# Performance work log

Hardware: AMD Instinct MI355X
Metric: run time of the kernel (lower is better)

## Reference

```python
"""Hybrid streaming-encoder residual block (one layer, post-norm DeepNorm).

Layer l (x: (BATCH, SEQ, D_MODEL)):
  x = LN1(alpha*x + 0.5*SwiGLU_1(x))                 # macaron first half-step FFN
  h = x
  P = h @ W_in                                        # single combined projection, columns split into head groups
  o_gla = GLA head group (4 heads, chunked gated linear attention, low-rank forget gate, per-head RMSNorm, swish output gate)
  o_dsa = DSA head group (8 heads, lightweight indexer -> top-k -> gather selected keys -> softmax attention, NoPE)
  x = LN2(alpha*x + concat(o_gla, o_dsa) @ W_out)     # one output projection
  x = LN3(alpha*x + 0.5*SwiGLU_2(x))                 # macaron second half-step FFN
All token mixing is chunk-causal with CHUNK = 64 (GLA is causal per frame; DSA
may read its own chunk and all earlier chunks).
Inputs: x (BATCH, SEQ, D_MODEL) float32 plus per-layer stacked weights (leading DEPTH axis).
Output: (BATCH, SEQ, D_MODEL).
"""
import jax, jax.numpy as jnp
from jax import lax
import numpy as np

D_MODEL = 1024
BATCH = 8
SEQ = 4096
DEPTH = 1

CHUNK = 64
Q_BLOCK = 128

MIX_WIDTH = D_MODEL
GLA_WIDTH = MIX_WIDTH // 2
DSA_WIDTH = MIX_WIDTH - GLA_WIDTH

GLA_HEADS = 4
GLA_DV = GLA_WIDTH // GLA_HEADS
GLA_DK = GLA_DV // 2
GLA_QK = GLA_HEADS * GLA_DK
GLA_LOWRANK = 16
GLA_TAU = 16.0

DSA_HEADS = 8
DSA_DH = DSA_WIDTH // DSA_HEADS
IDX_HEADS = 8
IDX_DIM = 64
TOPK_MAX = 256

D_FF = 2816

LN_EPS = 1e-5
RMS_EPS = 1e-6
DEEPNORM_ALPHA = (2.0 * DEPTH) ** 0.25
DEEPNORM_BETA = (8.0 * DEPTH) ** -0.25

IN_SPLITS = (GLA_QK, GLA_QK, GLA_WIDTH, GLA_WIDTH, GLA_LOWRANK,
             DSA_WIDTH, DSA_WIDTH, DSA_WIDTH, IDX_HEADS * IDX_DIM, IDX_DIM, IDX_HEADS)
IN_TOTAL = 2 * GLA_QK + 2 * GLA_WIDTH + GLA_LOWRANK + 3 * DSA_WIDTH + IDX_HEADS * IDX_DIM + IDX_DIM + IDX_HEADS


def layer_norm(x, g, b):
    xf = x.astype(jnp.float32)
    mu = jnp.mean(xf, axis=-1, keepdims=True)
    xc = xf - mu
    var = jnp.mean(xc * xc, axis=-1, keepdims=True)
    return (xc * lax.rsqrt(var + LN_EPS) * g + b).astype(x.dtype)


def swiglu_ffn(x, w_gu, w_down):
    gu = x @ w_gu
    g, u = jnp.split(gu, 2, axis=-1)
    return (jax.nn.silu(g) * u) @ w_down


def gla_chunked(q, k, v, log_a):
    """Gated linear attention, chunk form. q, k, log_a: (B,T,H,dk) f32; v: (B,T,H,dv) f32.
    S_t = diag(a_t) S_{t-1} + k_t^T v_t ;  o_t = q_t S_t."""
    B, T, H, dk = q.shape
    dv = v.shape[-1]
    n = T // CHUNK

    def to_chunks(t):
        return t.reshape(B, n, CHUNK, H, t.shape[-1]).transpose(1, 0, 3, 2, 4)

    qc, kc, vc, ac = to_chunks(q), to_chunks(k), to_chunks(v), to_chunks(log_a)
    causal = jnp.tril(jnp.ones((CHUNK, CHUNK), dtype=bool))

    def step(S, inp):
        qn, kn, vn, an = inp
        b = jnp.cumsum(an, axis=-2)
        b_last = b[:, :, -1:, :]
        diff = b[:, :, :, None, :] - b[:, :, None, :, :]
        diff = jnp.where(causal[None, None, :, :, None], diff, -jnp.inf)
        A = jnp.einsum('bhid,bhjd,bhijd->bhij', qn, kn, jnp.exp(diff))
        o = jnp.einsum('bhij,bhjv->bhiv', A, vn) + jnp.einsum('bhid,bhdv->bhiv', qn * jnp.exp(b), S)
        S_new = jnp.exp(b_last[:, :, 0, :])[..., None] * S + jnp.einsum(
            'bhjd,bhjv->bhdv', kn * jnp.exp(b_last - b), vn)
        return S_new, o

    S0 = jnp.zeros((B, H, dk, dv), jnp.float32)
    _, o = lax.scan(step, S0, (qc, kc, vc, ac))
    return o.transpose(1, 0, 3, 2, 4).reshape(B, T, H, dv)


def dsa_attention(q, k, v, q_idx, k_idx, w_idx):
    """Indexer-selected sparse attention.
    q,k,v: (B,T,H,Dh); q_idx: (B,T,Hi,Di); k_idx: (B,T,Di); w_idx: (B,T,Hi).
    I[t,s] = sum_h w[t,h] relu(q_idx[t,h].k_idx[s]) over chunk-causal admissible s;
    each query attends to its top-k keys, gathered."""
    B, T, H, Dh = q.shape
    topk = min(TOPK_MAX, T // 4)
    nb = T // Q_BLOCK
    key_chunk = jnp.arange(T) // CHUNK
    k_idx32 = k_idx.astype(jnp.float32)
    scale = Dh ** -0.5

    def to_blocks(t):
        return jnp.moveaxis(t.reshape((B, nb, Q_BLOCK) + t.shape[2:]), 1, 0)

    def gather_rows(table, idx):
        return jax.vmap(lambda tb, ib: tb[ib])(table, idx)

    def block(args):
        qb, qib, wb, start = args
        q_chunk = (start + jnp.arange(Q_BLOCK)) // CHUNK
        adm = key_chunk[None, :] <= q_chunk[:, None]
        s = jax.nn.relu(jnp.einsum('bqhd,bsd->bqhs', qib.astype(jnp.float32), k_idx32))
        score = jnp.einsum('bqh,bqhs->bqs', wb.astype(jnp.float32), s)
        score = jnp.where(adm[None], score, -jnp.inf)
        _, idx = lax.top_k(score, topk)
        valid = key_chunk[idx] <= q_chunk[None, :, None]
        kg = gather_rows(k, idx)
        vg = gather_rows(v, idx)
        logits = jnp.einsum('bqhd,bqkhd->bqhk', qb, kg).astype(jnp.float32) * scale
        logits = jnp.where(valid[:, :, None, :], logits, -jnp.inf)
        p = jax.nn.softmax(logits, axis=-1)
        return jnp.einsum('bqhk,bqkhd->bqhd', p.astype(vg.dtype), vg)

    starts = jnp.arange(nb) * Q_BLOCK
    out = lax.map(block, (to_blocks(q), to_blocks(q_idx), to_blocks(w_idx), starts))
    return jnp.moveaxis(out, 0, 1).reshape(B, T, H * Dh)


def hybrid_mixer(h, w_in, w_gla_a2, b_gla_a, gla_norm_g, w_out):
    B, T, _ = h.shape
    f32 = jnp.float32
    proj = h @ w_in
    offs = [int(o) for o in np.cumsum(IN_SPLITS)[:-1]]
    gq, gk, gv, gg, ga, dq, dk, dv, iq, ik, iw = jnp.split(proj, offs, axis=-1)

    q = gq.astype(f32).reshape(B, T, GLA_HEADS, GLA_DK) * (GLA_DK ** -0.5)
    k = gk.astype(f32).reshape(B, T, GLA_HEADS, GLA_DK)
    v = gv.astype(f32).reshape(B, T, GLA_HEADS, GLA_DV)
    log_a = (jax.nn.log_sigmoid((ga @ w_gla_a2 + b_gla_a).astype(f32)) / GLA_TAU).reshape(B, T, GLA_HEADS, GLA_DK)
    o = gla_chunked(q, k, v, log_a)
    o = o * lax.rsqrt(jnp.mean(o * o, axis=-1, keepdims=True) + RMS_EPS) * gla_norm_g.astype(f32)
    o_gla = (o.reshape(B, T, GLA_WIDTH) * jax.nn.silu(gg.astype(f32))).astype(h.dtype)

    o_dsa = dsa_attention(
        dq.reshape(B, T, DSA_HEADS, DSA_DH),
        dk.reshape(B, T, DSA_HEADS, DSA_DH),
        dv.reshape(B, T, DSA_HEADS, DSA_DH),
        iq.reshape(B, T, IDX_HEADS, IDX_DIM) * (IDX_DIM ** -0.5),
        ik,
        iw * (IDX_HEADS ** -0.5),
    ).astype(h.dtype)

    return jnp.concatenate([o_gla, o_dsa], axis=-1) @ w_out


def setup_inputs(seed: int = 0) -> dict:
    key = jax.random.key(seed)
    ks = jax.random.split(key, 17)
    nrm = lambda k, shape, fan_in, gain=1.0: jax.random.normal(k, shape, jnp.float32) * (gain * fan_in ** -0.5)
    return {
        "x": jax.random.normal(ks[0], (BATCH, SEQ, D_MODEL), jnp.float32),
        "w_in": nrm(ks[1], (DEPTH, D_MODEL, IN_TOTAL), D_MODEL),
        "w_gla_a2": nrm(ks[2], (DEPTH, GLA_LOWRANK, GLA_QK), GLA_LOWRANK),
        "b_gla_a": 0.1 * jax.random.normal(ks[3], (DEPTH, GLA_QK), jnp.float32),
        "gla_norm_g": 1.0 + 0.02 * jax.random.normal(ks[4], (DEPTH, GLA_DV), jnp.float32),
        "w_out": nrm(ks[5], (DEPTH, MIX_WIDTH, D_MODEL), MIX_WIDTH, DEEPNORM_BETA),
        "ffn1_w_gu": nrm(ks[6], (DEPTH, D_MODEL, 2 * D_FF), D_MODEL),
        "ffn1_w_down": nrm(ks[7], (DEPTH, D_FF, D_MODEL), D_FF, DEEPNORM_BETA),
        "ffn2_w_gu": nrm(ks[8], (DEPTH, D_MODEL, 2 * D_FF), D_MODEL),
        "ffn2_w_down": nrm(ks[9], (DEPTH, D_FF, D_MODEL), D_FF, DEEPNORM_BETA),
        "ln1_g": 1.0 + 0.02 * jax.random.normal(ks[10], (DEPTH, D_MODEL), jnp.float32),
        "ln1_b": 0.02 * jax.random.normal(ks[11], (DEPTH, D_MODEL), jnp.float32),
        "ln2_g": 1.0 + 0.02 * jax.random.normal(ks[12], (DEPTH, D_MODEL), jnp.float32),
        "ln2_b": 0.02 * jax.random.normal(ks[13], (DEPTH, D_MODEL), jnp.float32),
        "ln3_g": 1.0 + 0.02 * jax.random.normal(ks[14], (DEPTH, D_MODEL), jnp.float32),
        "ln3_b": 0.02 * jax.random.normal(ks[15], (DEPTH, D_MODEL), jnp.float32),
    }


def reference(x, w_in, w_gla_a2, b_gla_a, gla_norm_g, w_out, ffn1_w_gu, ffn1_w_down,
              ffn2_w_gu, ffn2_w_down, ln1_g, ln1_b, ln2_g, ln2_b, ln3_g, ln3_b):
    for l in range(DEPTH):
        x = layer_norm(DEEPNORM_ALPHA * x + 0.5 * swiglu_ffn(x, ffn1_w_gu[l], ffn1_w_down[l]), ln1_g[l], ln1_b[l])
        x = layer_norm(DEEPNORM_ALPHA * x + hybrid_mixer(x, w_in[l], w_gla_a2[l], b_gla_a[l], gla_norm_g[l], w_out[l]),
                       ln2_g[l], ln2_b[l])
        x = layer_norm(DEEPNORM_ALPHA * x + 0.5 * swiglu_ffn(x, ffn2_w_gu[l], ffn2_w_down[l]), ln3_g[l], ln3_b[l])
    return x
```

## Files before the change

kernel.hip:

```cpp
#include <hip/hip_runtime.h>
#include <hip/hip_cooperative_groups.h>
#include <cstdio>
#include <cstdint>
namespace cg = cooperative_groups;
namespace pg8 {
#define PG8_LAS __attribute__((address_space(3)))
typedef unsigned short bf16_t;
typedef short bf16x8 __attribute__((ext_vector_type(8)));
typedef float f32x4 __attribute__((ext_vector_type(4)));
typedef unsigned u32x4 __attribute__((ext_vector_type(4)));
constexpr int BM = 256, BK = 64, HALF = 128, HTB = HALF * BK * 2  , STAGE_BYTES = 8 * HTB, NXCD = 8, WGM = 8;

__host__ __device__ __forceinline__ int lds_byte(int r, int c) { const int st = (r >> 4) * 2 + (c >> 5), rr = r & 15, cc = c & 31, ob = rr * 64 + cc * 2; return st * 1024 + (ob ^ (((ob >> 9) & 1) << 5)); }
__host__ __device__ __forceinline__ void stage_rc(int b, int& R, int& C) { const int st = b / 1024, sb = b % 1024, swz = sb ^ (((sb >> 9) & 1) << 5); R = (st >> 1) * 16 + swz / 64; C = (st & 1) * 32 + (swz % 64) / 2; }
__host__ __device__ __forceinline__ int perm32(int rho) { const int n = rho >> 4, i = rho & 15; return 8 * (i >> 2) + 4 * n + (i & 3); }

struct Unit { int pm, pn; };
struct Gemm { const bf16_t* A; const bf16_t* Bt; int M, N, K; };

struct StaticOrder {
    int nM, nN, nwg, G, c;
    __host__ __device__ void init(int M, int N, int G_, int c_) { nM = M / BM; nN = N / BM; nwg = nM * nN; G = G_; c = c_; }
    __host__ __device__ bool next(int i, Unit& u) const {
        const long L = (long)i * G + c; if (L >= nwg) return false;
// ... 264 lines not shown
    float pre[8]; float run = 0.f;
#pragma unroll
    for (int t = 0; t < 8; ++t) { const float* ga = PM + (size_t)(row0 + seg * 8 + t) * 128 + 64; float z = bias;
#pragma unroll
        for (int r = 0; r < 16; ++r) z += ga[r] * wcol[r];
        const float ls = fminf(z, 0.f) - __logf(1.0f + __expf(-fabsf(z)));
        run += ls * (1.f / 16.f); pre[t] = run; }
    SEGT[seg * 64 + d] = run;
    __syncthreads();
    float off = 0.f;
#pragma unroll
    for (int s = 0; s < 8; ++s) off += (s < seg) ? SEGT[s * 64 + d] : 0.f;
#pragma unroll
    for (int t = 0; t < 8; ++t) BL[(seg * 8 + t) * 65 + d] = pre[t] + off;
    __syncthreads();
}
__device__ __forceinline__ void gla_stage_vt(LAS unsigned char* lds, const bf16* P, int row0, int h, int tid) {
    LAS bf16* VT = (LAS bf16*)(lds + GL_VT);
#pragma unroll
    for (int i = 0; i < 2; ++i) { const int piece = tid + i * NTHREADS, j = piece >> 4, c = piece & 15, pj = perm64(j);
        const u32x4 v = *(const u32x4*)(P + (size_t)(row0 + j) * NIN + PC_GV + h * 128 + c * 8);
        VT[(c * 8 + 0) * 72 + pj] = (bf16)(v.x & 0xffff); VT[(c * 8 + 1) * 72 + pj] = (bf16)(v.x >> 16);
        VT[(c * 8 + 2) * 72 + pj] = (bf16)(v.y & 0xffff); VT[(c * 8 + 3) * 72 + pj] = (bf16)(v.y >> 16);
        VT[(c * 8 + 4) * 72 + pj] = (bf16)(v.z & 0xffff); VT[(c * 8 + 5) * 72 + pj] = (bf16)(v.z >> 16);
        VT[(c * 8 + 6) * 72 + pj] = (bf16)(v.w & 0xffff); VT[(c * 8 + 7) * 72 + pj] = (bf16)(v.w >> 16); }
}
__device__ __forceinline__ void gla_g1_item(LAS unsigned char* lds, const bf16* P, const float* PM, const float* w2, const float* ba, float* U, float* G, int item, int tid) {
    const int bh = item >> 6, n = item & 63, b = bh >> 2, h = bh & 3, row0 = b * T + n * 64;
    const int lane = tid & 63, wave = tid >> 6, l32 = lane & 31, hi = lane >> 5;
    gla_b(lds, PM, w2, ba, row0, h, tid);
    LAS float* BL = (LAS float*)(lds + GL_BL); LAS bf16* KHT = (LAS bf16*)(lds + GL_QS); LAS bf16* VT = (LAS bf16*)(lds + GL_VT);
    { const int j = tid >> 3, dg = tid & 7, pj = perm64(j);
      const u32x4 kv = *(const u32x4*)(P + (size_t)(row0 + j) * NIN + PC_GK + h * 64 + dg * 8);
      const unsigned kw[4] = {kv.x, kv.y, kv.z, kv.w};
#pragma unroll
      for (int e = 0; e < 8; ++e) { const int d = dg * 8 + e; const float kf = (e & 1) ? bfhi(kw[e >> 1]) : bflo(kw[e >> 1]);
          KHT[d * 72 + pj] = (bf16)f2bf(kf * __expf(BL[63 * 65 + d] - BL[j * 65 + d])); } }
    gla_stage_vt(lds, P, row0, h, tid);
    __syncthreads();
    { const int dvt = wave & 3, dt = wave >> 2;
      f32x16 acc;
#pragma unroll
      for (int r = 0; r < 16; ++r) acc[r] = 0.f;
#pragma unroll
      for (int s = 0; s < 4; ++s) { const bf16x8 a = *(const LAS bf16x8*)(VT + (dvt * 32 + l32) * 72 + s * 16 + hi * 8); const bf16x8 bb = *(const LAS bf16x8*)(KHT + (dt * 32 + l32) * 72 + s * 16 + hi * 8);
          acc = MFMA32(a, bb, acc); }
#pragma unroll
      for (int r = 0; r < 16; ++r) { const int dv = dvt * 32 + 8 * (r >> 2) + 4 * hi + (r & 3); U[((size_t)item * 128 + dv) * 64 + dt * 32 + l32] = acc[r]; } }
    if (tid < 64) G[item * 64 + tid] = __expf(BL[63 * 65 + tid]);
    __syncthreads();
}
__device__ __forceinline__ void gla_g3_item(LAS unsigned char* lds, const bf16* P, const float* PM, const float* w2, const float* ba, const float* gnorm, const float* U, bf16* O, int item, int tid) {
    const int bh = item >> 6, n = item & 63, b = bh >> 2, h = bh & 3, row0 = b * T + n * 64;
    const int lane = tid & 63, wave = tid >> 6, l32 = lane & 31, hi = lane >> 5;
    gla_b(lds, PM, w2, ba, row0, h, tid);
    LAS float* BL = (LAS float*)(lds + GL_BL); LAS bf16* QS = (LAS bf16*)(lds + GL_QS); LAS bf16* KS = (LAS bf16*)(lds + GL_KS);
    LAS bf16* VT = (LAS bf16*)(lds + GL_VT); LAS bf16* ST = (LAS bf16*)(lds + GL_ST); LAS float* RED = (LAS float*)(lds + GL_RED);
    { const int i = tid >> 3, dg = tid & 7;
      const u32x4 qv = *(const u32x4*)(P + (size_t)(row0 + i) * NIN + PC_GQ + h * 64 + dg * 8);
      const u32x4 kv = *(const u32x4*)(P + (size_t)(row0 + i) * NIN + PC_GK + h * 64 + dg * 8);
      const unsigned qw[4] = {qv.x, qv.y, qv.z, qv.w}, kw[4] = {kv.x, kv.y, kv.z, kv.w};
      unsigned qo[4], ko[4];
#pragma unroll
      for (int e2 = 0; e2 < 4; ++e2) { const float b0 = BL[i * 65 + dg * 8 + 2 * e2], b1 = BL[i * 65 + dg * 8 + 2 * e2 + 1];
          qo[e2] = pk2(bflo(qw[e2]) * __expf(b0) * 0.125f, bfhi(qw[e2]) * __expf(b1) * 0.125f);
          ko[e2] = pk2(bflo(kw[e2]) * __expf(-b0), bfhi(kw[e2]) * __expf(-b1)); }
      *(LAS u32x4*)(QS + i * 72 + dg * 8) = (u32x4){qo[0], qo[1], qo[2], qo[3]};
      *(LAS u32x4*)(KS + i * 72 + dg * 8) = (u32x4){ko[0], ko[1], ko[2], ko[3]}; }
    gla_stage_vt(lds, P, row0, h, tid);
#pragma unroll
    for (int i = 0; i < 4; ++i) { const int idx4 = tid + i * NTHREADS, dv = idx4 >> 4, d4 = (idx4 & 15) * 4;
        const f32x4 s = *(const f32x4*)(U + ((size_t)item * 128 + dv) * 64 + d4);
        *(LAS u32x2*)(ST + dv * 72 + d4) = (u32x2){pk2(s.x, s.y), pk2(s.z, s.w)}; }
    __syncthreads();
    const int dvt = wave & 3, it = wave >> 2;
    f32x16 o;
    {
      bf16x8 qfr[4];
#pragma unroll
      for (int s = 0; s < 4; ++s) qfr[s] = *(const LAS bf16x8*)(QS + (it * 32 + l32) * 72 + s * 16 + hi * 8);
      bf16x8 pf[2][2];
#pragma unroll
      for (int jt = 0; jt < 2; ++jt) { f32x16 a;
#pragma unroll
          for (int r = 0; r < 16; ++r) a[r] = 0.f;
#pragma unroll
          for (int s = 0; s < 4; ++s) { const bf16x8 kf = *(const LAS bf16x8*)(KS + (jt * 32 + l32) * 72 + s * 16 + hi * 8); a = MFMA32(kf, qfr[s], a); }
          const int i = it * 32 + l32;
#pragma unroll
          for (int r = 0; r < 16; ++r) { const int j = jt * 32 + 8 * (r >> 2) + 4 * hi + (r & 3); a[r] = (j <= i) ? a[r] : 0.f; }
#pragma unroll
          for (int s2 = 0; s2 < 2; ++s2) { u32x4 w; w.x = pk2(a[8 * s2 + 0], a[8 * s2 + 1]); w.y = pk2(a[8 * s2 + 2], a[8 * s2 + 3]); w.z = pk2(a[8 * s2 + 4], a[8 * s2 + 5]); w.w = pk2(a[8 * s2 + 6], a[8 * s2 + 7]);
              pf[jt][s2] = __builtin_bit_cast(bf16x8, w); } }
#pragma unroll
      for (int r = 0; r < 16; ++r) o[r] = 0.f;
#pragma unroll
      for (int jt = 0; jt < 2; ++jt)
#pragma unroll
          for (int s2 = 0; s2 < 2; ++s2) { const bf16x8 vf = *(const LAS bf16x8*)(VT + (dvt * 32 + l32) * 72 + jt * 32 + s2 * 16 + hi * 8); o = MFMA32(vf, pf[jt][s2], o); }
#pragma unroll
      for (int s = 0; s < 4; ++s) { const bf16x8 sf = *(const LAS bf16x8*)(ST + (dvt * 32 + l32) * 72 + s * 16 + hi * 8); o = MFMA32(sf, qfr[s], o); }
    }
    float ss = 0.f;
#pragma unroll
    for (int r = 0; r < 16; ++r) ss += o[r] * o[r];
    ss += __shfl_xor(ss, 32);
    if (hi == 0) RED[dvt * 64 + it * 32 + l32] = ss;
    __syncthreads();
    { const int i = it * 32 + l32; const float tot = RED[i] + RED[64 + i] + RED[128 + i] + RED[192 + i];
      const float rs = 1.0f / sqrtf(tot * (1.f / 128.f) + RMS_EPS);
#pragma unroll
      for (int g = 0; g < 4; ++g) { const int dv0 = dvt * 32 + 8 * g + 4 * hi;
          const u32x2 gg = *(const u32x2*)(P + (size_t)(row0 + i) * NIN + PC_GG + h * 128 + dv0);
          const f32x4 gn = *(const f32x4*)(gnorm + dv0);
          const float o0 = o[4 * g + 0] * rs * gn.x * silu(bflo(gg.x)), o1 = o[4 * g + 1] * rs * gn.y * silu(bfhi(gg.x));
          const float o2 = o[4 * g + 2] * rs * gn.z * silu(bflo(gg.y)), o3 = o[4 * g + 3] * rs * gn.w * silu(bfhi(gg.y));
          *(u32x2*)(O + (size_t)(row0 + i) * D + h * 128 + dv0) = (u32x2){pk2(o0, o1), pk2(o2, o3)}; } }
    __syncthreads();
}
__device__ __forceinline__ void vt_item(LAS unsigned char* lds, bf16* P, int item, int tid) {
    const int row0 = item * 64;
    LAS bf16* LV = (LAS bf16*)lds;
#pragma unroll
    for (int i = 0; i < 8; ++i) { const int piece = tid + i * NTHREADS, key = piece >> 6, c16 = piece & 63;
        *(LAS u32x4*)(LV + key * 520 + c16 * 8) = *(const u32x4*)(P + (size_t)(row0 + key) * NIN + PC_DV + c16 * 8); }
    __syncthreads();
    const int col = tid; bf16* dst = P + (size_t)(row0 + (col >> 3)) * NIN + PC_DV + (col & 7) * 64;
#pragma unroll
    for (int pg = 0; pg < 8; ++pg) { unsigned e[8];
#pragma unroll
        for (int jj = 0; jj < 8; ++jj) { const int pos = pg * 8 + jj; const int key = (pos & 32) + (pos & 16) + 8 * (jj >> 2) + 4 * ((pos >> 3) & 1) + (jj & 3); e[jj] = LV[key * 520 + col]; }
        *(u32x4*)(dst + pg * 8) = (u32x4){e[0] | (e[1] << 16), e[2] | (e[3] << 16), e[4] | (e[5] << 16), e[6] | (e[7] << 16)}; }
    __syncthreads();
}

__device__ __forceinline__ unsigned okey(float x) { unsigned bits = __builtin_bit_cast(unsigned, x); if (bits == 0x80000000u) bits = 0u; return bits ^ ((unsigned)((int)bits >> 31) | 0x80000000u); }
__device__ __forceinline__ void dsa_item(LAS unsigned char* lds, const bf16* P, const float* PM, bf16* O, float* scr, int b, int c, int tid) {
    LAS unsigned* BMK = (LAS unsigned*)lds;
    const int lane = tid & 63, wave = __builtin_amdgcn_readfirstlane(tid >> 6), l32 = lane & 31, hi = lane >> 5;
    const int row0 = b * T + c * 64, nk64 = c + 1;
    const bf16* Kb = P + (size_t)(b * T) * NIN;
    for (int rt = 0; rt < 2; ++rt) {
        const int qbase = row0 + wave * 8 + rt * 4;
        {
            bf16x8 qf[4];
            { const int hh = l32 >> 2, q = l32 & 3; const bf16* qp = P + (size_t)(qbase + q) * NIN + PC_IQ + hh * 64 + hi * 8;
#pragma unroll
              for (int s = 0; s < 4; ++s) qf[s] = *(const bf16x8*)(qp + s * 16); }
            float w[4][4];
#pragma unroll
            for (int q = 0; q < 4; ++q)
#pragma unroll
                for (int g = 0; g < 4; ++g) w[q][g] = PM[(size_t)(qbase + q) * 128 + 80 + 2 * g + hi] * (0.125f * 0.35355339059327373f);
            const int ntile = 2 * nk64;
            bf16x8 kf[4];
            { const bf16* kp = Kb + (size_t)l32 * NIN + PC_IK + hi * 8;
#pragma unroll
              for (int s = 0; s < 4; ++s) kf[s] = *(const bf16x8*)(kp + s * 16); }
            for (int kt = 0; kt < ntile; ++kt) {
                bf16x8 kn[4];
                { const int ktn = (kt + 1 < ntile) ? kt + 1 : kt; const bf16* kp = Kb + (size_t)(ktn * 32 + l32) * NIN + PC_IK + hi * 8;
#pragma unroll
                  for (int s = 0; s < 4; ++s) kn[s] = *(const bf16x8*)(kp + s * 16); }
                f32x16 acc;
#pragma unroll
                for (int r = 0; r < 16; ++r) acc[r] = 0.f;
#pragma unroll
                for (int s = 0; s < 4; ++s) acc = MFMA32(qf[s], kf[s], acc);
                float part[4];
#pragma unroll
                for (int q = 0; q < 4; ++q) { float p = 0.f;
#pragma unroll
                    for (int g = 0; g < 4; ++g) p += w[q][g] * fmaxf(acc[4 * g + q], 0.f);
                    part[q] = p + __shfl_xor(p, 32); }
                const float a0 = hi ? part[2] : part[0], a1 = hi ? part[3] : part[1];
                scr[(2 * hi) * 4096 + kt * 32 + l32] = a0; scr[(2 * hi + 1) * 4096 + kt * 32 + l32] = a1;
#pragma unroll
                for (int s = 0; s < 4; ++s) kf[s] = kn[s];
            }
        }
        __builtin_amdgcn_fence(__ATOMIC_RELEASE, "workgroup"); asm volatile("s_waitcnt vmcnt(0)" ::: "memory");
        __builtin_amdgcn_fence(__ATOMIC_ACQUIRE, "workgroup");
        for (int q = 0; q < 4; ++q) {
            LAS unsigned* bmrow = BMK + (wave * 8 + rt * 4 + q) * 129;
            if (c < 4) {
                for (int j = 0; j <= c; ++j) if (lane < 2) bmrow[2 * j + lane] = 0xffffffffu;
            } else {
                unsigned kx[64];
#pragma unroll
                for (int g = 0; g < 4; ++g) {
                    if (g * 16 <= c) {
#pragma unroll
                        for (int jj = 0; jj < 16; ++jj) { const int j = g * 16 + jj; unsigned bits = __builtin_bit_cast(unsigned, scr[q * 4096 + j * 64 + lane]); if (bits == 0x80000000u) bits = 0u; kx[j] = (j <= c) ? bits : 0xff800000u; }
                    } else {
#pragma unroll
                        for (int jj = 0; jj < 16; ++jj) kx[g * 16 + jj] = 0xff800000u;
                    }
                }
                LAS unsigned* HIST = (LAS unsigned*)(lds + 33280 + wave * 6656); LAS unsigned* LIST = HIST + 1024; LAS unsigned* DENSE = LIST + 512;
#pragma unroll
                for (int i = 0; i < 4; ++i) *(LAS u32x4*)(HIST + i * 256 + lane * 4) = (u32x4){0u, 0u, 0u, 0u};
#pragma unroll
                for (int g = 0; g < 4; ++g) if (g * 16 <= c) {
#pragma unroll
                    for (int jj = 0; jj < 16; ++jj) { int bi = (int)__builtin_fmaf(__builtin_bit_cast(float, kx[g * 16 + jj]), 64.f, 512.f); bi = min(max(bi, 0), 1023);
                        __hip_atomic_fetch_add(HIST + bi, 1u, __ATOMIC_RELAXED, __HIP_MEMORY_SCOPE_WORKGROUP); }
                }
                int bstar, nb, cabove;
                { unsigned hs[16];
#pragma unroll
                  for (int i = 0; i < 4; ++i) { const u32x4 v = *(const LAS u32x4*)(HIST + lane * 16 + i * 4); hs[4 * i] = v.x; hs[4 * i + 1] = v.y; hs[4 * i + 2] = v.z; hs[4 * i + 3] = v.w; }
                  unsigned tl = 0;
#pragma unroll
                  for (int i = 0; i < 16; ++i) tl += hs[i];
                  unsigned incl = tl;
#pragma unroll
                  for (int o = 1; o < 64; o <<= 1) { const unsigned t = __shfl_down(incl, o); incl += (lane + o < 64) ? t : 0u; }
                  const unsigned above = incl - tl;
                  const unsigned long long own = __ballot(above < 256u && incl >= 256u);
                  unsigned cum = above; int lb = 0, lnb = 0, lca = 0; bool found = false;
#pragma unroll
                  for (int i = 15; i >= 0; --i) { const bool hit = !found && (cum + hs[i] >= 256u); lb = hit ? i : lb; lnb = hit ? (int)hs[i] : lnb; lca = hit ? (int)cum : lca; found = found || hit; cum += hs[i]; }
                  const int ol = own ? (int)__builtin_ctzll(own) : 0;
                  bstar = __shfl(lb, ol) + 16 * ol; nb = __shfl(lnb, ol); cabove = __shfl(lca, ol);
                  if (!own) bstar = 0; }
                bool fast = (bstar > 0) && (bstar < 1023) && (nb <= 64);
                unsigned thrbits = 0u; int n_ge = 0, need = 256 - cabove; unsigned ck = 0u, thr = 0u;
                if (fast) {
                    unsigned kt = 0;
#pragma unroll
                    for (int g = 0; g < 4; ++g) if (g * 16 <= c) {
#pragma unroll
                        for (int jj = 0; jj < 16; ++jj) { const unsigned v = kx[g * 16 + jj]; int bi = (int)__builtin_fmaf(__builtin_bit_cast(float, v), 64.f, 512.f); bi = min(max(bi, 0), 1023);
                            LIST[min(kt, 7u) * 64 + lane] = v; kt += (bi == bstar) ? 1u : 0u; }
                    }
                    if (__ballot(kt > 8u)) fast = false;
                    else {
                        unsigned incl = kt;
#pragma unroll
                        for (int o = 1; o < 64; o <<= 1) { const unsigned t = __shfl_up(incl, o); incl += (lane >= o) ? t : 0u; }
                        const unsigned off = incl - kt;
#pragma unroll
                        for (int i = 0; i < 8; ++i) if ((unsigned)i < kt) DENSE[off + i] = LIST[i * 64 + lane];
                        const unsigned cb = (lane < nb) ? DENSE[lane] : 0xff800000u;
                        ck = (lane < nb) ? (cb ^ ((unsigned)((int)cb >> 31) | 0x80000000u)) : 0u;
                        for (int bit = 31; bit >= 0; --bit) { const unsigned cand = thr | (1u << bit); if ((int)__popcll(__ballot(ck >= cand)) >= need) thr = cand; }
                        n_ge = (int)__popcll(__ballot(ck >= thr));
                        thrbits = (thr & 0x80000000u) ? (thr ^ 0x80000000u) : ~thr;
                    }
                }
                if (fast) {
                    const float thrf = __builtin_bit_cast(float, thrbits);
                    if (n_ge == need) {
#pragma unroll
                        for (int g = 0; g < 4; ++g) if (g * 16 <= c) {
#pragma unroll
                            for (int jj = 0; jj < 16; ++jj) { const int j = g * 16 + jj; const unsigned long long mm = __ballot(__builtin_bit_cast(float, kx[j]) >= thrf);
                                if (lane < 2) bmrow[2 * j + lane] = lane ? (unsigned)(mm >> 32) : (unsigned)mm; }
                        }
                    } else {
                        int need2 = need - (int)__popcll(__ballot(ck > thr));
#pragma unroll
                        for (int g = 0; g < 4; ++g) if (g * 16 <= c) {
#pragma unroll
                            for (int jj = 0; jj < 16; ++jj) { const int j = g * 16 + jj; const float xv = __builtin_bit_cast(float, kx[j]);
                                const unsigned long long gt = __ballot(xv > thrf); unsigned long long eq = __ballot(xv == thrf);
                                int ne = __popcll(eq);
                                while (ne > need2) { eq &= ~(1ull << (63 - __clzll((long long)eq))); --ne; }
                                need2 -= ne;
                                const unsigned long long mm = gt | eq;
                                if (lane < 2) bmrow[2 * j + lane] = lane ? (unsigned)(mm >> 32) : (unsigned)mm; }
                        }
                    }
                } else {
#pragma unroll
                    for (int j = 0; j < 64; ++j) { const unsigned b = kx[j]; kx[j] = (b == 0xff800000u) ? 0u : (b ^ ((unsigned)((int)b >> 31) | 0x80000000u)); }
                    unsigned cur = 0u;
                    for (int bit = 31; bit >= 0; --bit) {
                        const unsigned cand = cur | (1u << bit); int cnt = 0;
#pragma unroll
                        for (int g = 0; g < 4; ++g) if (g * 16 <= c) {
#pragma unroll
                            for (int jj = 0; jj < 16; ++jj) cnt += __popcll(__ballot(kx[g * 16 + jj] >= cand));
                        }
                        if (cnt >= 256) cur = cand;
                    }
                    int cgt = 0;
#pragma unroll
                    for (int g = 0; g < 4; ++g) if (g * 16 <= c) {
#pragma unroll
                        for (int jj = 0; jj < 16; ++jj) cgt += __popcll(__ballot(kx[g * 16 + jj] > cur));
                    }
                    int need3 = 256 - cgt;
#pragma unroll
                    for (int g = 0; g < 4; ++g) if (g * 16 <= c) {
#pragma unroll
                        for (int jj = 0; jj < 16; ++jj) { const int j = g * 16 + jj;
                            const unsigned long long gt = __ballot(kx[j] > cur); unsigned long long eq = __ballot(kx[j] == cur);
                            int ne = __popcll(eq);
                            while (ne > need3) { eq &= ~(1ull << (63 - __clzll((long long)eq))); --ne; }
                            need3 -= ne;
                            const unsigned long long mm = gt | eq;
                            if (lane < 2) bmrow[2 * j + lane] = lane ? (unsigned)(mm >> 32) : (unsigned)mm; }
                    }
                }
            }
        }
    }
    __syncthreads();
    {
        const int h = wave;
        LAS bf16* QL = (LAS bf16*)(lds + 33280 + wave * 9216);
        { const bf16* qp = P + (size_t)(row0 + lane) * NIN + PC_DQ + h * 64;
#pragma unroll
          for (int pc = 0; pc < 8; ++pc) *(LAS u32x4*)(QL + lane * 72 + pc * 8) = *(const u32x4*)(qp + pc * 8); }
        f32x16 oacc[2][2];
#pragma unroll
        for (int a = 0; a < 2; ++a)
#pragma unroll
            for (int bq = 0; bq < 2; ++bq)
#pragma unroll
                for (int r = 0; r < 16; ++r) oacc[a][bq][r] = 0.f;
        float lsum[2] = {0.f, 0.f};
        const float cs = 0.125f * 1.4426950408889634f;
        const int ntile = 2 * nk64;
        bf16x8 kf[4];
        { const bf16* kp = Kb + (size_t)l32 * NIN + PC_DK + h * 64 + hi * 8;
#pragma unroll
          for (int s = 0; s < 4; ++s) kf[s] = *(const bf16x8*)(kp + s * 16); }
        for (int kt = 0; kt < ntile; ++kt) {
            bf16x8 kn[4], vf[2][2];
#pragma unroll
            for (int dt = 0; dt < 2; ++dt) { const int col = h * 64 + dt * 32 + l32;
                const bf16* vp = Kb + (size_t)((kt >> 1) * 64 + (col >> 3)) * NIN + PC_DV + (col & 7) * 64 + (kt & 1) * 32 + hi * 8;
                vf[dt][0] = *(const bf16x8*)vp; vf[dt][1] = *(const bf16x8*)(vp + 16); }
            { const int ktn = (kt + 1 < ntile) ? kt + 1 : kt;
              const bf16* kp = Kb + (size_t)(ktn * 32 + l32) * NIN + PC_DK + h * 64 + hi * 8;
#pragma unroll
              for (int s = 0; s < 4; ++s) kn[s] = *(const bf16x8*)(kp + s * 16); }
#pragma unroll
            for (int qt = 0; qt < 2; ++qt) {
                f32x16 S;
#pragma unroll
                for (int r = 0; r < 16; ++r) S[r] = 0.f;
#pragma unroll
                for (int s = 0; s < 4; ++s) { const bf16x8 qfr = *(const LAS bf16x8*)(QL + (qt * 32 + l32) * 72 + s * 16 + hi * 8); S = MFMA32(kf[s], qfr, S); }
                const unsigned wsh = BMK[(qt * 32 + l32) * 129 + kt] >> (4 * hi);
                float p[16]; float ls = 0.f;
#pragma unroll
                for (int r = 0; r < 16; ++r) { const int bp = 8 * (r >> 2) + (r & 3); const float e = __builtin_amdgcn_exp2f(S[r] * cs);
                    const int mk = ((int)(wsh << (31 - bp))) >> 31; p[r] = __builtin_bit_cast(float, __builtin_bit_cast(int, e) & mk); ls += p[r]; }
                lsum[qt] += ls;
// ... 8 lines not shown
            }
#pragma unroll
            for (int s = 0; s < 4; ++s) kf[s] = kn[s];
        }
#pragma unroll
        for (int qt = 0; qt < 2; ++qt) { const float tot = lsum[qt] + __shfl_xor(lsum[qt], 32); const float inv = 1.0f / tot;
            bf16* orow = O + (size_t)(row0 + qt * 32 + l32) * D + 512 + h * 64;
#pragma unroll
            for (int dt = 0; dt < 2; ++dt)
#pragma unroll
                for (int g = 0; g < 4; ++g) { const int d0 = dt * 32 + 8 * g + 4 * hi;
                    *(u32x2*)(orow + d0) = (u32x2){pk2(oacc[dt][qt][4 * g] * inv, oacc[dt][qt][4 * g + 1] * inv), pk2(oacc[dt][qt][4 * g + 2] * inv, oacc[dt][qt][4 * g + 3] * inv)}; } }
    }
    __syncthreads();
}

#define XB_TMO      128
#define XB_XCNT(j)  (256  + 64 * (j))
#define XB_XSUB(j)  (1280 + 64 * (j))
#define XB_XGEN(j)  (2304 + 64 * (j))
#define XB_TOP      3328
#define XB_TOPGEN   3392
#define XCD_BAR_WORDS 3456
#define XB_SPIN_CAP (1u << 18)

__device__ __forceinline__ unsigned xb_ld(unsigned* p)              { return __hip_atomic_load(p, __ATOMIC_RELAXED, __HIP_MEMORY_SCOPE_AGENT); }
__device__ __forceinline__ unsigned xb_add(unsigned* p, unsigned v) { return __hip_atomic_fetch_add(p, v, __ATOMIC_RELAXED, __HIP_MEMORY_SCOPE_AGENT); }
__device__ __forceinline__ unsigned xb_xcc_id() { return (unsigned)__builtin_amdgcn_s_getreg((3 << 11) | 20) & 0xFu; }
#define XB_SPIN(cond, bar) do { unsigned _sp = 0; while (cond) { __builtin_amdgcn_s_sleep(1); \
    if ((++_sp & 255u) == 0u) { if (xb_ld(&(bar)[XB_TMO])) break; if (_sp > XB_SPIN_CAP) { atomicAdd(&(bar)[XB_TMO], 1u); break; } } } } while (0)

struct XcdBarrier {
    unsigned* bar; unsigned x;
    volatile LAS unsigned* st;
};

__device__ __forceinline__ XcdBarrier xcd_barrier_post(unsigned* bar, volatile LAS unsigned* st) {
    XcdBarrier b; b.bar = bar; b.x = xb_xcc_id(); b.st = st;
    if (threadIdx.x == 0) (void)xb_add(&bar[XB_XCNT(b.x)], 1u);
    return b;
}
__device__ __forceinline__ void xcd_barrier_complete(unsigned* bar, unsigned x, unsigned& nloc, unsigned& nx) {
    const unsigned G = gridDim.x * gridDim.y * gridDim.z;
    unsigned sum, cnt, mine, sp = 0u;
    for (;;) {
        sum = 0u; cnt = 0u; mine = 0u;
#pragma unroll
        for (unsigned j = 0; j < 16; ++j) { const unsigned c = xb_ld(&bar[XB_XCNT(j)]); sum += c; cnt += (c > 0u) ? 1u : 0u; mine = (j == x) ? c : mine; }
        if (sum == G) break;
        __builtin_amdgcn_s_sleep(1);
        if ((++sp & 255u) == 0u) { if (xb_ld(&bar[XB_TMO])) break; if (sp > XB_SPIN_CAP) { atomicAdd(&bar[XB_TMO], 1u); break; } }
    }
    nloc = mine > 0u ? mine : 1u; nx = cnt > 0u ? cnt : 1u;
}

__device__ __forceinline__ void xcd_barrier(const XcdBarrier& b) {
    asm volatile("s_waitcnt vmcnt(0)" ::: "memory");
    __syncthreads();
    if (threadIdx.x == 0) {
        unsigned* bar = b.bar;
        __builtin_amdgcn_s_waitcnt(0);
        unsigned nloc = b.st[0], nx = b.st[1];
        if (nloc == 0u) { xcd_barrier_complete(bar, b.x, nloc, nx); b.st[0] = nloc; b.st[1] = nx; }
        const unsigned old = xb_add(&bar[XB_XSUB(b.x)], 1u);
        const unsigned gen = old / nloc;
        if (old + 1u == (gen + 1u) * nloc) {
            __builtin_amdgcn_fence(__ATOMIC_RELEASE, "agent");
            asm volatile("s_waitcnt vmcnt(0)" ::: "memory");
            const unsigned og = xb_add(&bar[XB_TOP], 1u);
            const unsigned tg = og / nx;
            if (og + 1u == (tg + 1u) * nx) xb_add(&bar[XB_TOPGEN], 1u);
            else XB_SPIN(xb_ld(&bar[XB_TOPGEN]) == tg, bar);
            __builtin_amdgcn_fence(__ATOMIC_ACQUIRE, "agent");
            xb_add(&bar[XB_XGEN(b.x)], 1u);
            asm volatile("s_waitcnt vmcnt(0)" ::: "memory");
        } else {
            XB_SPIN(xb_ld(&bar[XB_XGEN(b.x)]) == gen, bar);
            __builtin_amdgcn_fence(__ATOMIC_ACQUIRE, "agent");
            asm volatile("s_waitcnt vmcnt(0)" ::: "memory");
        }
    }
    __syncthreads();
}

struct Args { const float* in[16]; float* out; unsigned char* ws; };
#define PHASE_BEGIN() \
    const __attribute__((address_space(4))) Args* ap = (const __attribute__((address_space(4))) Args*)__builtin_amdgcn_kernarg_segment_ptr(); asm volatile("" : "+s"(ap)); \
    unsigned char* ws = ap->ws; int tid = threadIdx.x; asm volatile("" : "+v"(tid)); \
    const int lane = tid & 63, wave = __builtin_amdgcn_readfirstlane(tid >> 6); const int G = gridDim.x, bx = blockIdx.x; const int gw = bx * 8 + wave, NGW = G * 8; \
    (void)lane; (void)gw; (void)NGW; (void)ws
__global__ void __launch_bounds__(NTHREADS, 2) hymba_fwd(Args args) {
    extern __shared__ __attribute__((aligned(16))) unsigned char lds_raw[];
    LAS unsigned char* lds = (LAS unsigned char*)lds_raw;
    cg::grid_group grid = cg::this_grid();
    XcdBarrier xbar;
    { volatile LAS unsigned* MISC = (volatile LAS unsigned*)(lds + 131072 + 512);
      if (threadIdx.x < 64) MISC[threadIdx.x] = 0u;
      __syncthreads();
      const __attribute__((address_space(4))) Args* ap0 = (const __attribute__((address_space(4))) Args*)__builtin_amdgcn_kernarg_segment_ptr();
      xbar = xcd_barrier_post((unsigned*)ap0->ws, MISC + 8); }
    {
        PHASE_BEGIN();
        const float* x = ap->in[0]; const float* w_in = ap->in[1]; const float* w_out = ap->in[5];
        const float* f1gu = ap->in[6]; const float* f1d = ap->in[7]; const float* f2gu = ap->in[8]; const float* f2d = ap->in[9];
        bf16 *W1GU = (bf16*)(ws + WS_W1GU), *W1D = (bf16*)(ws + WS_W1D), *WIN = (bf16*)(ws + WS_WIN), *WOUT = (bf16*)(ws + WS_WOUT), *W2GU = (bf16*)(ws + WS_W2GU), *W2D = (bf16*)(ws + WS_W2D);
        bf16* XB = (bf16*)(ws + WS_XB);
        LAS float* scr = (LAS float*)(lds + wave * 16384);
        constexpr int I_GU = (D / 64) * (2 * FF / 32), I_D = (FF / 64) * (D / 32), I_IN = (D / 64) * (NIN / 32), I_OUT = (D / 64) * (D / 32);
        constexpr int NITEMS = 2 * I_GU + 2 * I_D + I_IN + I_OUT;
        for (int it = gw; it < NITEMS; it += NGW) {
            int r = it;
            if (r < I_GU) { transpose_item(f1gu, D, 2 * FF, 2 * FF, W1GU, scr, r, lane, MapGU()); continue; } r -= I_GU;
            if (r < I_GU) { transpose_item(f2gu, D, 2 * FF, 2 * FF, W2GU, scr, r, lane, MapGU()); continue; } r -= I_GU;
            if (r < I_D) { transpose_item(f1d, FF, D, D, W1D, scr, r, lane, MapId()); continue; } r -= I_D;
            if (r < I_D) { transpose_item(f2d, FF, D, D, W2D, scr, r, lane, MapId()); continue; } r -= I_D;
            if (r < I_IN) { transpose_item(w_in, D, IN_TOTAL, NIN, WIN, scr, r, lane, MapIn()); continue; } r -= I_IN;
            transpose_item(w_out, D, D, D, WOUT, scr, r, lane, MapId());
        }
        const size_t n8 = (size_t)M * D / 8;
        for (size_t i = (size_t)bx * NTHREADS + tid; i < n8; i += (size_t)G * NTHREADS) {
            const f32x4 a = ((const f32x4*)x)[2 * i], c = ((const f32x4*)x)[2 * i + 1];
            ((u32x4*)XB)[i] = (u32x4){pk2(a.x, a.y), pk2(a.z, a.w), pk2(c.x, c.y), pk2(c.z, c.w)};
        }
    }
    grid.sync();
    { PHASE_BEGIN(); pg8::Gemm g{(bf16*)(ws + WS_XB), (bf16*)(ws + WS_W1GU), M, 2 * FF, D}; pg8::StaticOrder S; S.init(M, 2 * FF, G, bx); pg8::EpiSwiglu E{(bf16*)(ws + WS_H), FF};
      pg8::gemm_phase<pg8::EpiSwiglu, pg8::StaticOrder, true, true>(lds, g, S, E); }
    xcd_barrier(xbar);
    { PHASE_BEGIN(); pg8::Gemm g{(bf16*)(ws + WS_H), (bf16*)(ws + WS_W1D), M, D, FF}; pg8::StaticOrder S; S.init(M, D, G, bx); pg8::EpiResF32 E{ap->in[0], (float*)(ws + WS_Y), D, ALPHA, 0.5f};
      pg8::gemm_phase<pg8::EpiResF32, pg8::StaticOrder, true, true>(lds, g, S, E); }
    xcd_barrier(xbar);
    { PHASE_BEGIN(); ln_rows((const float*)(ws + WS_Y), ap->in[10], ap->in[11], ap->out, (bf16*)(ws + WS_XB), gw, NGW, lane); }
    xcd_barrier(xbar);
    { PHASE_BEGIN(); pg8::Gemm g{(bf16*)(ws + WS_XB), (bf16*)(ws + WS_WIN), M, NIN, D}; pg8::StaticOrder S; S.init(M, NIN, G, bx); pg8::EpiProj E{(bf16*)(ws + WS_P), NIN, (float*)(ws + WS_PM), NIN / 256 - 1};
      pg8::gemm_phase<pg8::EpiProj, pg8::StaticOrder, true, true>(lds, g, S, E); }
    xcd_barrier(xbar);
    { PHASE_BEGIN();
      for (int it = bx; it < NB * 4 * 64; it += G) gla_g1_item(lds, (const bf16*)(ws + WS_P), (const float*)(ws + WS_PM), ap->in[2], ap->in[3], (float*)(ws + WS_U), (float*)(ws + WS_G), it, tid);
      for (int it = bx; it < NB * 64; it += G) vt_item(lds, (bf16*)(ws + WS_P), it, tid); }
    xcd_barrier(xbar);
    { PHASE_BEGIN(); float* U = (float*)(ws + WS_U); const float* GD = (const float*)(ws + WS_G);
      const int gt = bx * NTHREADS + tid;
      if (gt < NB * 4 * 4096) { const int bh = gt >> 12, e2 = (gt & 4095) * 2, d = e2 & 63; float s0 = 0.f, s1 = 0.f;
#pragma unroll 4
          for (int n = 0; n < 64; ++n) { const int item = bh * 64 + n; float* up = U + (size_t)item * 8192 + e2;
              const float u0 = up[0], u1 = up[1], g0 = GD[item * 64 + d], g1 = GD[item * 64 + d + 1];
              up[0] = s0; up[1] = s1; s0 = g0 * s0 + u0; s1 = g1 * s1 + u1; } } }
    xcd_barrier(xbar);
    { PHASE_BEGIN();
      for (int it = bx; it < NB * 4 * 64; it += G) gla_g3_item(lds, (const bf16*)(ws + WS_P), (const float*)(ws + WS_PM), ap->in[2], ap->in[3], ap->in[4], (const float*)(ws + WS_U), (bf16*)(ws + WS_O), it, tid); }
    xcd_barrier(xbar);
    { PHASE_BEGIN();
      float* scr = (float*)(ws + (bx < 128 ? WS_XB : WS_U)) + ((size_t)(bx & 127) * 8 + wave) * 16384;
      for (int pi = bx; pi < NB * 32; pi += G) { const int b = pi >> 5, c1 = pi & 31;
          dsa_item(lds, (const bf16*)(ws + WS_P), (const float*)(ws + WS_PM), (bf16*)(ws + WS_O), scr, b, 63 - c1, tid);
          dsa_item(lds, (const bf16*)(ws + WS_P), (const float*)(ws + WS_PM), (bf16*)(ws + WS_O), scr, b, c1, tid); } }
    xcd_barrier(xbar);
    { PHASE_BEGIN(); pg8::Gemm g{(bf16*)(ws + WS_O), (bf16*)(ws + WS_WOUT), M, D, D}; pg8::StaticOrder S; S.init(M, D, G, bx); pg8::EpiResF32 E{ap->out, (float*)(ws + WS_Y), D, ALPHA, 1.0f};
      pg8::gemm_phase<pg8::EpiResF32, pg8::StaticOrder, true, true>(lds, g, S, E); }
    xcd_barrier(xbar);
    { PHASE_BEGIN(); ln_rows((const float*)(ws + WS_Y), ap->in[12], ap->in[13], ap->out, (bf16*)(ws + WS_XB), gw, NGW, lane); }
    xcd_barrier(xbar);
    { PHASE_BEGIN(); pg8::Gemm g{(bf16*)(ws + WS_XB), (bf16*)(ws + WS_W2GU), M, 2 * FF, D}; pg8::StaticOrder S; S.init(M, 2 * FF, G, bx); pg8::EpiSwiglu E{(bf16*)(ws + WS_H), FF};
      pg8::gemm_phase<pg8::EpiSwiglu, pg8::StaticOrder, true, true>(lds, g, S, E); }
    xcd_barrier(xbar);
    { PHASE_BEGIN(); pg8::Gemm g{(bf16*)(ws + WS_H), (bf16*)(ws + WS_W2D), M, D, FF}; pg8::StaticOrder S; S.init(M, D, G, bx); pg8::EpiResF32 E{ap->out, (float*)(ws + WS_Y), D, ALPHA, 0.5f};
      pg8::gemm_phase<pg8::EpiResF32, pg8::StaticOrder, true, true>(lds, g, S, E); }
    xcd_barrier(xbar);
    { PHASE_BEGIN(); ln_rows((const float*)(ws + WS_Y), ap->in[14], ap->in[15], ap->out, (bf16*)nullptr, gw, NGW, lane); }
}

extern "C" void kernel_launch(void* const* d_in, const int* in_sizes, int n_in, void* d_out, int out_size, void* d_ws, size_t ws_size, hipStream_t stream) {
    static int grid = 0;
    if (grid == 0) {
        if (n_in != 16 || in_sizes[0] != M * D || out_size != M * D || ws_size < WS_END) { fprintf(stderr, "kernel_launch: unexpected shapes (n_in %d, in0 %d, out %d, ws %zu)\n", n_in, n_in > 0 ? in_sizes[0] : -1, out_size, ws_size); grid = -1; return; }
        int dev = 0, cus = 0, per_cu = 0;
        hipGetDevice(&dev); hipDeviceGetAttribute(&cus, hipDeviceAttributeMultiprocessorCount, dev);
        if (hipFuncSetAttribute((const void*)hymba_fwd, hipFuncAttributeMaxDynamicSharedMemorySize, LDS_BYTES) != hipSuccess) { fprintf(stderr, "kernel_launch: hipFuncSetAttribute failed\n"); grid = -1; return; }
        if (hipOccupancyMaxActiveBlocksPerMultiprocessor(&per_cu, (const void*)hymba_fwd, NTHREADS, LDS_BYTES) != hipSuccess || per_cu < 1) { fprintf(stderr, "kernel_launch: occupancy query says %d blocks per CU\n", per_cu); per_cu = 1; }
        (void)hipGetLastError();
        grid = cus;
    }
    if (grid < 0) return;
    if (hipMemsetAsync(d_ws, 0, 16384, stream) != hipSuccess) { fprintf(stderr, "kernel_launch: memset of the barrier words failed\n"); return; }
    Args a{};
    for (int i = 0; i < 16; ++i) a.in[i] = (const float*)d_in[i];
    a.out = (float*)d_out; a.ws = (unsigned char*)d_ws;
    void* kargs[] = {&a};
    hipError_t e = hipLaunchCooperativeKernel((const void*)hymba_fwd, dim3(grid), dim3(NTHREADS), kargs, LDS_BYTES, stream);
    if (e != hipSuccess) fprintf(stderr, "kernel_launch: cooperative launch failed: %s (grid %d)\n", hipGetErrorString(e), grid);
}
```

Before: 2.564 ms.

## Stage DSA indexer keys in shared LDS with double buffering, remap work items

The DSA indexer score loop previously had every wave load its own copy of the indexer keys from global memory, one 32-key tile at a time. Now the whole workgroup cooperatively loads each 64-key block into a padded, double-buffered LDS tile that all waves share, with the next block prefetched into registers. This cuts redundant global and L2 traffic at the cost of a workgroup barrier per key block and extra LDS, so the histogram scratch region is moved to a higher offset. Work items are also remapped so consecutive blocks handle different batches of the same chunk pair, which changes load balance and cache locality.

```diff
diff --git a/kernel.hip b/kernel.hip
--- a/kernel.hip
+++ b/kernel.hip
@@ -440,31 +440,33 @@
             for (int q = 0; q < 4; ++q)
 #pragma unroll
                 for (int g = 0; g < 4; ++g) w[q][g] = PM[(size_t)(qbase + q) * 128 + 80 + 2 * g + hi] * (0.125f * 0.35355339059327373f);
-            const int ntile = 2 * nk64;
-            bf16x8 kf[4];
-            { const bf16* kp = Kb + (size_t)l32 * NIN + PC_IK + hi * 8;
-#pragma unroll
-              for (int s = 0; s < 4; ++s) kf[s] = *(const bf16x8*)(kp + s * 16); }
-            for (int kt = 0; kt < ntile; ++kt) {
-                bf16x8 kn[4];
-                { const int ktn = (kt + 1 < ntile) ? kt + 1 : kt; const bf16* kp = Kb + (size_t)(ktn * 32 + l32) * NIN + PC_IK + hi * 8;
-#pragma unroll
-                  for (int s = 0; s < 4; ++s) kn[s] = *(const bf16x8*)(kp + s * 16); }
-                f32x16 acc;
-#pragma unroll
-                for (int r = 0; r < 16; ++r) acc[r] = 0.f;
-#pragma unroll
-                for (int s = 0; s < 4; ++s) acc = MFMA32(qf[s], kf[s], acc);
-                float part[4];
-#pragma unroll
-                for (int q = 0; q < 4; ++q) { float p = 0.f;
-#pragma unroll
-                    for (int g = 0; g < 4; ++g) p += w[q][g] * fmaxf(acc[4 * g + q], 0.f);
-                    part[q] = p + __shfl_xor(p, 32); }
-                const float a0 = hi ? part[2] : part[0], a1 = hi ? part[3] : part[1];
-                scr[(2 * hi) * 4096 + kt * 32 + l32] = a0; scr[(2 * hi + 1) * 4096 + kt * 32 + l32] = a1;
-#pragma unroll
-                for (int s = 0; s < 4; ++s) kf[s] = kn[s];
+            LAS bf16* KI = (LAS bf16*)(lds + 33280);
+            const int ldkey = tid >> 3, ldpart = tid & 7;
+            const bf16* gsrc = Kb + (size_t)ldkey * NIN + PC_IK + ldpart * 8;
+            u32x4 stg = *(const u32x4*)gsrc;
+            *(LAS u32x4*)(KI + ldkey * 72 + ldpart * 8) = stg;
+            __syncthreads();
+            for (int kb = 0; kb < nk64; ++kb) {
+                if (kb + 1 < nk64) stg = *(const u32x4*)(gsrc + (size_t)(kb + 1) * 64 * NIN);
+                const LAS bf16* kbuf = KI + (kb & 1) * 4608;
+#pragma unroll
+                for (int sub = 0; sub < 2; ++sub) {
+                    f32x16 acc;
+#pragma unroll
+                    for (int r = 0; r < 16; ++r) acc[r] = 0.f;
+#pragma unroll
+                    for (int s = 0; s < 4; ++s) { const bf16x8 kf = *(const LAS bf16x8*)(kbuf + (sub * 32 + l32) * 72 + s * 16 + hi * 8); acc = MFMA32(qf[s], kf, acc); }
+                    float part[4];
+#pragma unroll
+                    for (int q = 0; q < 4; ++q) { float p = 0.f;
+#pragma unroll
+                        for (int g = 0; g < 4; ++g) p += w[q][g] * fmaxf(acc[4 * g + q], 0.f);
+                        part[q] = p + __shfl_xor(p, 32); }
+                    const float a0 = hi ? part[2] : part[0], a1 = hi ? part[3] : part[1];
+                    scr[(2 * hi) * 4096 + kb * 64 + sub * 32 + l32] = a0; scr[(2 * hi + 1) * 4096 + kb * 64 + sub * 32 + l32] = a1;
+                }
+                if (kb + 1 < nk64) *(LAS u32x4*)(KI + ((kb + 1) & 1) * 4608 + ldkey * 72 + ldpart * 8) = stg;
+                __syncthreads();
             }
         }
         __builtin_amdgcn_fence(__ATOMIC_RELEASE, "workgroup"); asm volatile("s_waitcnt vmcnt(0)" ::: "memory");
@@ -485,7 +487,7 @@
                         for (int jj = 0; jj < 16; ++jj) kx[g * 16 + jj] = 0xff800000u;
                     }
                 }
-                LAS unsigned* HIST = (LAS unsigned*)(lds + 33280 + wave * 6656); LAS unsigned* LIST = HIST + 1024; LAS unsigned* DENSE = LIST + 512;
+                LAS unsigned* HIST = (LAS unsigned*)(lds + 51712 + wave * 6656); LAS unsigned* LIST = HIST + 1024; LAS unsigned* DENSE = LIST + 512;
 #pragma unroll
                 for (int i = 0; i < 4; ++i) *(LAS u32x4*)(HIST + i * 256 + lane * 4) = (u32x4){0u, 0u, 0u, 0u};
 #pragma unroll
@@ -800,7 +802,7 @@
     xcd_barrier(xbar);
     { PHASE_BEGIN();
       float* scr = (float*)(ws + (bx < 128 ? WS_XB : WS_U)) + ((size_t)(bx & 127) * 8 + wave) * 16384;
-      for (int pi = bx; pi < NB * 32; pi += G) { const int b = pi >> 5, c1 = pi & 31;
+      for (int pi = bx; pi < NB * 32; pi += G) { const int b = pi & 7, c1 = pi >> 3;
           dsa_item(lds, (const bf16*)(ws + WS_P), (const float*)(ws + WS_PM), (bf16*)(ws + WS_O), scr, b, 63 - c1, tid);
           dsa_item(lds, (const bf16*)(ws + WS_P), (const float*)(ws + WS_PM), (bf16*)(ws + WS_O), scr, b, c1, tid); } }
     xcd_barrier(xbar);
```

After: 2.412 ms. -5.9%, faster.
